# Kernel tuning notes

Hardware: AMD Instinct MI355X
Metric: run time of the kernel (lower is better)

Reference implementation:

```python
import jax, jax.numpy as jnp
from jax import lax

D_MODEL = 1024
BATCH = 8
SEQ = 2048
DEPTH = 1
DEC_BATCH = 128
DEC_SEQ = 8

M_HEADS = 4
M_HEAD_DIM = D_MODEL // M_HEADS
M_WIDTH = M_HEADS * M_HEAD_DIM
CONV_W = 4
G_HEADS = 4
G_DK = D_MODEL // (2 * G_HEADS)
G_DV = D_MODEL // G_HEADS
G_KW = G_HEADS * G_DK
G_VW = G_HEADS * G_DV
G_RANK = 16
G_TAU = 16.0
D_FF = 2816
CHUNK = 64
EPS = 1e-6


IN_SPLITS = (M_WIDTH, M_WIDTH, M_WIDTH, 2 * M_HEADS, G_KW, G_KW, G_VW, G_VW, G_RANK, D_MODEL, D_MODEL)
IN_WIDTH = 3 * M_WIDTH + 2 * M_HEADS + 2 * G_KW + 2 * G_VW + G_RANK + 2 * D_MODEL


def _rmsnorm(x, g):
    xf = x.astype(jnp.float32)
    y = xf * lax.rsqrt(jnp.mean(xf * xf, axis=-1, keepdims=True) + EPS)
    return (y * g.astype(jnp.float32)).astype(x.dtype)


def _head_norm(h, g, dtype):
    y = h * lax.rsqrt(jnp.mean(h * h, axis=-1, keepdims=True) + EPS)
    B, H, T, d = h.shape
    y = y.transpose(0, 2, 1, 3).reshape(B, T, H * d)
    return (y * g.astype(jnp.float32)).astype(dtype)


def _swiglu(h, w_up, w_down):
    a, g = jnp.split(h @ w_up, 2, axis=-1)
    return (jax.nn.silu(g) * a) @ w_down


def _causal_conv(u, buf, w, b):
    full = jnp.concatenate([buf.astype(u.dtype), u], axis=1)
    T = u.shape[1]
    y = b
    for j in range(CONV_W):
        y = y + full[:, j:j + T] * w[j]
    return y, full[:, full.shape[1] - (CONV_W - 1):]


def _chunk_len(T):
    return CHUNK if T % CHUNK == 0 else T


def _to_chunks(a, L):
    B, H, T = a.shape[:3]
    a = a.reshape(B, H, T // L, L, *a.shape[3:])
    return jnp.moveaxis(a, 2, 0)


def _mlstm_scan(q, k, v, ig, lf, C0, n0, m0):
    B, H, T, d = q.shape
    L = _chunk_len(T)
    xs = tuple(_to_chunks(a, L) for a in (q, k, v, ig, lf))
    causal = jnp.tril(jnp.ones((L, L), dtype=bool))

    def step(carry, inp):
        C, n, m = carry
        qb, kb, vb, ib, fb = inp
        b = jnp.cumsum(fb, axis=-1)
        m_t = b + jnp.maximum(m[..., None], lax.cummax(ib - b, axis=2))
        inter = jnp.exp(b + m[..., None] - m_t)
        logD = b[..., :, None] - b[..., None, :] + ib[..., None, :] - m_t[..., :, None]
        Dm = jnp.exp(jnp.where(causal, logD, -jnp.inf))
        s = jnp.einsum('bhtd,bhsd->bhts', qb, kb) * Dm
        num = inter[..., None] * jnp.einsum('bhtd,bhed->bhte', qb, C) + jnp.einsum('bhts,bhse->bhte', s, vb)
        den = inter * jnp.einsum('bhtd,bhd->bht', qb, n) + jnp.sum(s, axis=-1)
        h = num / jnp.maximum(jnp.abs(den), jnp.exp(-m_t))[..., None]
        m_L = m_t[..., -1]
        w = jnp.exp(b[..., -1:] - b + ib - m_L[..., None])
        decay = jnp.exp(b[..., -1] + m - m_L)
        C_new = decay[..., None, None] * C + jnp.einsum('bhs,bhse,bhsd->bhed', w, vb, kb)
        n_new = decay[..., None] * n + jnp.einsum('bhs,bhsd->bhd', w, kb)
        return (C_new, n_new, m_L), h

    (C, n, m), hc = lax.scan(step, (C0, n0, m0), xs)
    h = jnp.moveaxis(hc, 0, 2).reshape(B, H, T, d)
    return h, C, n, m


def _gla_scan(q, k, v, la, S0):
    B, H, T, _ = q.shape
    dv = v.shape[-1]
    L = _chunk_len(T)
    xs = tuple(_to_chunks(a, L) for a in (q, k, v, la))
    causal = jnp.tril(jnp.ones((L, L), dtype=bool))[:, :, None]

    def step(S, inp):
        qb, kb, vb, ab = inp
        A = jnp.cumsum(ab, axis=2)
        inter = jnp.einsum('bhtd,bhde->bhte', qb * jnp.exp(A), S)
        diff = jnp.where(causal, A[:, :, :, None, :] - A[:, :, None, :, :], -jnp.inf)
        att = jnp.einsum('bhtd,bhtsd,bhsd->bhts', qb, jnp.exp(diff), kb)
        o = inter + jnp.einsum('bhts,bhse->bhte', att, vb)
        A_L = A[:, :, -1]
        S_new = jnp.exp(A_L)[..., None] * S + jnp.einsum('bhsd,bhse->bhde', kb * jnp.exp(A_L[:, :, None] - A), vb)
        return S_new, o

    S, oc = lax.scan(step, S0, xs)
    o = jnp.moveaxis(oc, 0, 2).reshape(B, H, T, dv)
    return o, S


def _mixer(h, conv_buf, C0, n0, m0, S0, W, l):
    B, T, _ = h.shape
    dt = h.dtype
    f32 = jnp.float32
    proj = h @ W['w_in'][l]
    idx, acc = [], 0
    for wdt in IN_SPLITS[:-1]:
        acc += wdt
        idx.append(acc)
    u_m, v_m, o_m, if_m, q_g, k_g, v_g, r_g, a_g, g_a, g_b = jnp.split(proj, idx, axis=-1)

    c, conv_new = _causal_conv(u_m, conv_buf, W['conv_w'][l], W['conv_b'][l])
    ch = jax.nn.silu(c).reshape(B, T, M_HEADS, M_HEAD_DIM)
    q = jnp.einsum('bthd,hde->bhte', ch, W['w_mq'][l]).astype(f32)
    k = (jnp.einsum('bthd,hde->bhte', ch, W['w_mk'][l]) * (M_HEAD_DIM ** -0.5)).astype(f32)
    v = v_m.reshape(B, T, M_HEADS, M_HEAD_DIM).transpose(0, 2, 1, 3).astype(f32)
    gates = (if_m.reshape(B, T, 2, M_HEADS) + W['b_if'][l]).astype(f32)
    ig = gates[:, :, 0].transpose(0, 2, 1)
    lf = jax.nn.log_sigmoid(gates[:, :, 1]).transpose(0, 2, 1)
    hm, C, n, m = _mlstm_scan(q, k, v, ig, lf, C0.astype(f32), n0.astype(f32), m0.astype(f32))
    hm = jax.nn.sigmoid(o_m) * _head_norm(hm, W['g_mhead'][l], dt)

    qg = (q_g.reshape(B, T, G_HEADS, G_DK).transpose(0, 2, 1, 3) * (G_DK ** -0.5)).astype(f32)
    kg = k_g.reshape(B, T, G_HEADS, G_DK).transpose(0, 2, 1, 3).astype(f32)
    vg = v_g.reshape(B, T, G_HEADS, G_DV).transpose(0, 2, 1, 3).astype(f32)
    la = jax.nn.log_sigmoid((a_g @ W['w_a2'][l] + W['b_a'][l]).astype(f32)) / G_TAU
    la = la.reshape(B, T, G_HEADS, G_DK).transpose(0, 2, 1, 3)
    og, S = _gla_scan(qg, kg, vg, la, S0.astype(f32))
    og = jax.nn.silu(r_g) * _head_norm(og, W['g_ghead'][l], dt)

    y = jax.nn.sigmoid(g_a) * (hm @ W['w_pa'][l]) + jax.nn.sigmoid(g_b) * (og @ W['w_pb'][l])
    out = y @ W['w_o'][l]
    return out, conv_new.astype(dt), C.astype(dt), n.astype(dt), m.astype(dt), S.astype(dt)


def _trunk(x, st_conv, st_C, st_n, st_m, st_S, W):
    convs, Cs, ns, ms, Ss = [], [], [], [], []
    for l in range(DEPTH):
        x = x + 0.5 * _swiglu(_rmsnorm(x, W['g_ffn1'][l]), W['w_ffn1_up'][l], W['w_ffn1_down'][l])
        mix, cv, C, n, m, S = _mixer(_rmsnorm(x, W['g_mix'][l]), st_conv[l], st_C[l], st_n[l], st_m[l], st_S[l], W, l)
        x = x + mix
        x = x + 0.5 * _swiglu(_rmsnorm(x, W['g_ffn2'][l]), W['w_ffn2_up'][l], W['w_ffn2_down'][l])
        convs.append(cv); Cs.append(C); ns.append(n); ms.append(m); Ss.append(S)
    y = _rmsnorm(x, W['g_final'])
    return y, jnp.stack(convs), jnp.stack(Cs), jnp.stack(ns), jnp.stack(ms), jnp.stack(Ss)


def setup_inputs(seed: int = 0) -> dict:
    key = jax.random.key(seed)
    ks = iter(jax.random.split(key, 40))
    nrm = lambda shape, s: jax.random.normal(next(ks), shape, jnp.float32) * s
    gain = lambda shape: 1.0 + nrm(shape, 0.05)
    f_bias = jnp.linspace(3.0, 6.0, M_HEADS, dtype=jnp.float32)
    b_if = jnp.stack([nrm((DEPTH, M_HEADS), 0.1), f_bias + nrm((DEPTH, M_HEADS), 0.1)], axis=1)
    return {
        "x_prompt": nrm((BATCH, SEQ, D_MODEL), 1.0),
        "x_sample": nrm((DEC_BATCH, DEC_SEQ, D_MODEL), 1.0),
        "state_conv": nrm((DEPTH, DEC_BATCH, CONV_W - 1, M_WIDTH), 1.0),
        "state_mlstm_C": nrm((DEPTH, DEC_BATCH, M_HEADS, M_HEAD_DIM, M_HEAD_DIM), 0.1),
        "state_mlstm_n": nrm((DEPTH, DEC_BATCH, M_HEADS, M_HEAD_DIM), 0.1),
        "state_mlstm_m": nrm((DEPTH, DEC_BATCH, M_HEADS), 1.0),
        "state_gla_S": nrm((DEPTH, DEC_BATCH, G_HEADS, G_DK, G_DV), 0.1),
        "g_ffn1": gain((DEPTH, D_MODEL)),
        "w_ffn1_up": nrm((DEPTH, D_MODEL, 2 * D_FF), D_MODEL ** -0.5),
        "w_ffn1_down": nrm((DEPTH, D_FF, D_MODEL), D_FF ** -0.5),
        "g_mix": gain((DEPTH, D_MODEL)),
        "w_in": nrm((DEPTH, D_MODEL, IN_WIDTH), D_MODEL ** -0.5),
        "conv_w": nrm((DEPTH, CONV_W, M_WIDTH), CONV_W ** -0.5),
        "conv_b": nrm((DEPTH, M_WIDTH), 0.02),
        "w_mq": nrm((DEPTH, M_HEADS, M_HEAD_DIM, M_HEAD_DIM), M_HEAD_DIM ** -0.5),
        "w_mk": nrm((DEPTH, M_HEADS, M_HEAD_DIM, M_HEAD_DIM), M_HEAD_DIM ** -0.5),
        "b_if": b_if,
        "g_mhead": gain((DEPTH, M_WIDTH)),
        "w_a2": nrm((DEPTH, G_RANK, G_KW), G_RANK ** -0.5),
        "b_a": nrm((DEPTH, G_KW), 0.1),
        "g_ghead": gain((DEPTH, G_VW)),
        "w_pa": nrm((DEPTH, M_WIDTH, D_MODEL), M_WIDTH ** -0.5),
        "w_pb": nrm((DEPTH, G_VW, D_MODEL), G_VW ** -0.5),
        "w_o": nrm((DEPTH, D_MODEL, D_MODEL), D_MODEL ** -0.5),
        "g_ffn2": gain((DEPTH, D_MODEL)),
        "w_ffn2_up": nrm((DEPTH, D_MODEL, 2 * D_FF), D_MODEL ** -0.5),
        "w_ffn2_down": nrm((DEPTH, D_FF, D_MODEL), D_FF ** -0.5),
        "g_final": gain((D_MODEL,)),
    }


def reference(x_prompt, x_sample, state_conv, state_mlstm_C, state_mlstm_n, state_mlstm_m, state_gla_S,
              g_ffn1, w_ffn1_up, w_ffn1_down, g_mix, w_in, conv_w, conv_b, w_mq, w_mk, b_if, g_mhead,
              w_a2, b_a, g_ghead, w_pa, w_pb, w_o, g_ffn2, w_ffn2_up, w_ffn2_down, g_final):
    W = {
        'g_ffn1': g_ffn1, 'w_ffn1_up': w_ffn1_up, 'w_ffn1_down': w_ffn1_down, 'g_mix': g_mix,
        'w_in': w_in, 'conv_w': conv_w, 'conv_b': conv_b, 'w_mq': w_mq, 'w_mk': w_mk, 'b_if': b_if,
        'g_mhead': g_mhead, 'w_a2': w_a2, 'b_a': b_a, 'g_ghead': g_ghead, 'w_pa': w_pa, 'w_pb': w_pb,
        'w_o': w_o, 'g_ffn2': g_ffn2, 'w_ffn2_up': w_ffn2_up, 'w_ffn2_down': w_ffn2_down, 'g_final': g_final,
    }
    B = x_prompt.shape[0]
    dt = x_prompt.dtype
    z_conv = jnp.zeros((DEPTH, B, CONV_W - 1, M_WIDTH), dt)
    z_C = jnp.zeros((DEPTH, B, M_HEADS, M_HEAD_DIM, M_HEAD_DIM), dt)
    z_n = jnp.zeros((DEPTH, B, M_HEADS, M_HEAD_DIM), dt)
    z_m = jnp.zeros((DEPTH, B, M_HEADS), dt)
    z_S = jnp.zeros((DEPTH, B, G_HEADS, G_DK, G_DV), dt)
    y_prompt, conv_p, C_p, n_p, m_p, S_p = _trunk(x_prompt, z_conv, z_C, z_n, z_m, z_S, W)
    y_sample, conv_s, C_s, n_s, m_s, S_s = _trunk(x_sample, state_conv, state_mlstm_C, state_mlstm_n,
                                                  state_mlstm_m, state_gla_S, W)
    return (y_prompt, y_sample, conv_p, C_p, n_p, m_p, S_p, conv_s, C_s, n_s, m_s, S_s)
```

## Files before the change

### kernel.hip

```cpp
#include <hip/hip_runtime.h>
#include <cstdio>
#include <cstdint>
#include <hip/hip_cooperative_groups.h>
namespace cg = cooperative_groups;
namespace mk {
#define LAS __attribute__((address_space(3)))
#define GAS __attribute__((address_space(1)))
typedef unsigned short bf16_t;
typedef short bf16x8 __attribute__((ext_vector_type(8)));
typedef float f32x4 __attribute__((ext_vector_type(4)));
typedef float f32x2 __attribute__((ext_vector_type(2)));
typedef unsigned u32x4 __attribute__((ext_vector_type(4)));
typedef unsigned u32x2 __attribute__((ext_vector_type(2)));

constexpr int D = 1024, FF = 2816, T_P = 16384, T_S = 1024, T = T_P + T_S, SEQ = 2048, NB = 8, DEC_B = 128, DEC_T = 8;
constexpr int NH = 4, HD = 256, GDK = 128, GDV = 256, GKW = 512, INW = 8216;
constexpr int NWAVES = 8, NTHR = 512;
constexpr float EPS = 1e-6f;
constexpr int NCH_P = T_P / 64;
constexpr int NGRP = T / 64;

__device__ __forceinline__ unsigned f2bf(float f) { unsigned u = __builtin_bit_cast(unsigned, f); return (u + 0x7fffu + ((u >> 16) & 1u)) >> 16; }
__device__ __forceinline__ unsigned pk2(float lo, float hi) { return f2bf(lo) | (f2bf(hi) << 16); }
__device__ __forceinline__ float bf2f(unsigned short b) { return __builtin_bit_cast(float, (unsigned)b << 16); }
// ... 73 lines not shown
constexpr int BM = 256, BK = 64, HALF = 128, HTB = HALF * BK * 2, STAGE_BYTES = 8 * HTB, NXCD = 8, WGM = 8;
__host__ __device__ __forceinline__ int lds_byte(int r, int c) { const int st = (r >> 4) * 2 + (c >> 5), rr = r & 15, cc = c & 31, ob = rr * 64 + cc * 2; return st * 1024 + (ob ^ (((ob >> 9) & 1) << 5)); }
__host__ __device__ __forceinline__ void stage_rc(int b, int& R, int& C) { const int st = b / 1024, sb = b % 1024, swz = sb ^ (((sb >> 9) & 1) << 5); R = (st >> 1) * 16 + swz / 64; C = (st & 1) * 32 + (swz % 64) / 2; }
__host__ __device__ __forceinline__ int perm32(int rho) { const int n = rho >> 4, i = rho & 15; return 8 * (i >> 2) + 4 * n + (i & 3); }

struct Unit { int pm, pn, seg, z; };
struct Gemm { const bf16_t* A0; const bf16_t* B0; const bf16_t* A1; const bf16_t* B1; int lda, ldb, K, zA, zB; };
struct Sched {
    int nM0, nN0, nM1, nN1, n0, ntot, G, c;
    __device__ void init(int nM0_, int nN0_, int nz0, int nM1_, int nN1_, int nz1, int G_, int c_) { nM0 = nM0_; nN0 = nN0_; nM1 = nM1_; nN1 = nN1_; n0 = nM0 * nN0 * nz0; ntot = n0 + nM1 * nN1 * nz1; G = G_; c = c_; }
    __device__ bool next(int i, Unit& u) const {
        int L = i * G + c; if (L >= ntot) return false;
        int nM = nM0, nN = nN0; u.seg = 0; if (L >= n0) { L -= n0; nM = nM1; nN = nN1; u.seg = 1; }
        const int nwg = nM * nN; u.z = L / nwg; int wgid = L - u.z * nwg;
        { const int q = nwg / NXCD, r = nwg % NXCD, xcd = wgid % NXCD, off = wgid / NXCD; wgid = (xcd < r ? xcd * (q + 1) : r * (q + 1) + (xcd - r) * q) + off; }
        const int nig = WGM * nN, gid = wgid / nig, fm = gid * WGM, gsz = (nM - fm) < WGM ? (nM - fm) : WGM;
        u.pm = fm + ((wgid % nig) % gsz); u.pn = (wgid % nig) / gsz; return true;
    }
};
template <class Epi>
__device__ __forceinline__ void gemm_phase(LAS unsigned char* lds, const Gemm g, const Sched& S, const Epi& E) {
    int tid_ = threadIdx.x; asm volatile("" : "+v"(tid_));
    const int tid = tid_, wid = __builtin_amdgcn_readfirstlane(tid >> 6), lane = tid & 63, wr = wid >> 2, wc = wid & 3, fr = lane & 15, fq = lane >> 4;
    const int K = g.K, nt = K / BK;
    unsigned voffA[2], voffB[2];
#pragma unroll
    for (int i = 0; i < 2; ++i) { int R, C; stage_rc(tid * 16 + i * 8192, R, C); const int Rb = (R & ~31) + perm32(R & 31);
        voffA[i] = (unsigned)(R * g.lda + C) * 2u; voffB[i] = (unsigned)(Rb * g.ldb + C) * 2u; }
    const size_t kstep = (size_t)(BK * 2);
    const size_t hstepA = (size_t)HALF * g.lda * 2, hstepB = (size_t)HALF * g.ldb * 2;
    const unsigned ldsw = (unsigned)wid * 1024u;
    const int aoff = lds_byte(wr * 64 + fr, fq * 8), boff = lds_byte(wc * 32 + fr, fq * 8);
#define PG8_SA(b, h) (((b) * 2 + (h)) * HTB)
#define PG8_SB(b, h) ((4 + (b) * 2 + (h)) * HTB)
#define PG8_STAGE(bufoff, gbase, voff) do { _Pragma("unroll") for (int _i = 0; _i < 2; ++_i) \
        __builtin_amdgcn_global_load_lds((const unsigned*)((const char*)(gbase) + (voff)[_i]), (LAS unsigned*)(lds + (bufoff) + ldsw + _i * 8192), 16, 0, 0); } while (0)
#define PG8_LDA(dst, b, h) do { _Pragma("unroll") for (int m = 0; m < 4; ++m) _Pragma("unroll") for (int k = 0; k < 2; ++k) dst[m][k] = *(const LAS bf16x8*)(lds + PG8_SA(b, h) + aoff + m * 2048 + k * 1024); } while (0)
#define PG8_LDB(dst, b, h) do { _Pragma("unroll") for (int n = 0; n < 2; ++n) _Pragma("unroll") for (int k = 0; k < 2; ++k) dst[n][k] = *(const LAS bf16x8*)(lds + PG8_SB(b, h) + boff + n * 2048 + k * 1024); } while (0)
#define PG8_MMA(ai, bj, At, Bt) do { __builtin_amdgcn_s_setprio(1); _Pragma("unroll") for (int m = 0; m < 4; ++m) _Pragma("unroll") for (int n = 0; n < 2; ++n) _Pragma("unroll") for (int k = 0; k < 2; ++k) \
        acc[ai][bj][m][n] = __builtin_amdgcn_mfma_f32_16x16x32_bf16(Bt[n][k], At[m][k], acc[ai][bj][m][n], 0, 0, 0); __builtin_amdgcn_s_setprio(0); } while (0)
#define PG8_WAIT_V(n) asm volatile("s_waitcnt vmcnt(" #n ")" ::: "memory")
#define PG8_WAIT_L(n) asm volatile("s_waitcnt lgkmcnt(" #n ")" ::: "memory")
#define PG8_BAR __builtin_amdgcn_s_barrier()
#define PG8_SCHED __builtin_amdgcn_sched_barrier(0)
#define PG8_ABASE(u) ((const char*)((u).seg ? g.A1 : g.A0) + ((size_t)(u).z * g.zA) * 2 + (size_t)(u).pm * 2 * hstepA)
#define PG8_BBASE(u) ((const char*)((u).seg ? g.B1 : g.B0) + ((size_t)(u).z * g.zB) * 2 + (size_t)(u).pn * 2 * hstepB)
    Unit cur, nxt; int ui = 0;
// ... 12 lines not shown
    PG8_STAGE(PG8_SB(0, 0), cB, voffB); PG8_STAGE(PG8_SB(0, 1), cB + hstepB, voffB); PG8_STAGE(PG8_SA(0, 0), cA, voffA); PG8_STAGE(PG8_SA(0, 1), cA + hstepA, voffA);
    if (wr == 1) PG8_BAR;
    PG8_WAIT_V(2); PG8_BAR;
    PG8_STAGE(PG8_SB(1, 0), cB + kstep, voffB); PG8_STAGE(PG8_SA(1, 0), cA + kstep, voffA); PG8_STAGE(PG8_SB(1, 1), cB + hstepB + kstep, voffB);
    PG8_WAIT_V(6); PG8_BAR;
    for (;;) {
        const bool has_next = S.next(ui + 1, nxt);
        const char* nA = has_next ? PG8_ABASE(nxt) : cA; const char* nB = has_next ? PG8_BBASE(nxt) : cB;
        for (int t = 0; t < nt; t += 2) {
            const bool last = (t == nt - 2);
            const char* a1 = cA + (size_t)(t + 1) * kstep;
            const char* a2 = last ? nA : cA + (size_t)(t + 2) * kstep; const char* b2 = last ? nB : cB + (size_t)(t + 2) * kstep;
            const char* a3 = a2 + kstep; const char* b3 = b2 + kstep;
            PG8_LDB(B0, 0, 0); PG8_LDB(B1, 0, 1); PG8_SCHED; PG8_LDA(At, 0, 0); PG8_STAGE(PG8_SA(1, 1), a1 + hstepA, voffA);
            PG8_WAIT_V(8); PG8_WAIT_L(0); PG8_BAR; PG8_MMA(0, 0, At, B0); PG8_MMA(0, 1, At, B1); PG8_BAR; PG8_SCHED;
            PG8_LDA(At, 0, 1); PG8_STAGE(PG8_SB(0, 0), b2, voffB); PG8_STAGE(PG8_SB(0, 1), b2 + hstepB, voffB); PG8_STAGE(PG8_SA(0, 0), a2, voffA);
            PG8_WAIT_V(8); PG8_WAIT_L(0); PG8_BAR; PG8_MMA(1, 0, At, B0); PG8_MMA(1, 1, At, B1); PG8_BAR; PG8_SCHED;
            PG8_LDB(B0, 1, 0); PG8_LDB(B1, 1, 1); PG8_SCHED; PG8_LDA(At, 1, 0); PG8_STAGE(PG8_SA(0, 1), a2 + hstepA, voffA);
            PG8_WAIT_V(8); PG8_WAIT_L(0); PG8_BAR; PG8_MMA(0, 0, At, B0); PG8_MMA(0, 1, At, B1); PG8_BAR; PG8_SCHED;
            PG8_LDA(At, 1, 1); PG8_STAGE(PG8_SB(1, 0), b3, voffB); PG8_STAGE(PG8_SB(1, 1), b3 + hstepB, voffB); PG8_STAGE(PG8_SA(1, 0), a3, voffA);
            PG8_WAIT_V(8); PG8_WAIT_L(0); PG8_BAR; PG8_MMA(1, 0, At, B0); PG8_MMA(1, 1, At, B1); PG8_BAR; PG8_SCHED;
        }
        if (wr == 0) PG8_BAR;
        E(acc, cur, wr, wc, fr, fq);
        if (!has_next) break;
#pragma unroll
        for (int a = 0; a < 2; ++a)
#pragma unroll
            for (int b = 0; b < 2; ++b)
#pragma unroll
                for (int m = 0; m < 4; ++m)
#pragma unroll
                    for (int n = 0; n < 2; ++n) acc[a][b][m][n] = (f32x4){0.f, 0.f, 0.f, 0.f};
        cur = nxt; cA = nA; cB = nB; ++ui;
        if (wr == 1) PG8_BAR;
    }
    PG8_WAIT_V(0);
    PG8_BAR;
#undef PG8_SA
#undef PG8_SB
#undef PG8_STAGE
#undef PG8_LDA
#undef PG8_LDB
#undef PG8_MMA
#undef PG8_WAIT_V
#undef PG8_WAIT_L
#undef PG8_BAR
// ... 95 lines not shown
        f32x4 v[2][4];
#pragma unroll
        for (int r = 0; r < 2; ++r) { const int m = m0 + r; const float* xrow = m < T_P ? p.in[0] + (size_t)m * D : p.in[1] + (size_t)(m - T_P) * D; const f32x4* xr = (const f32x4*)xrow + lane;
#pragma unroll
            for (int j = 0; j < 4; ++j) v[r][j] = xr[64 * j]; }
#pragma unroll
        for (int r = 0; r < 2; ++r) { const int m = m0 + r; float s = 0.f;
#pragma unroll
            for (int j = 0; j < 4; ++j) s += (v[r][j].x * v[r][j].x + v[r][j].y * v[r][j].y) + (v[r][j].z * v[r][j].z + v[r][j].w * v[r][j].w);
            s = wave_sum(s);
            u32x2* o8 = (u32x2*)(XB + (size_t)m * D) + lane;
#pragma unroll
            for (int j = 0; j < 4; ++j) { u32x2 w; w.x = pk2(v[r][j].x, v[r][j].y); w.y = pk2(v[r][j].z, v[r][j].w); o8[64 * j] = w; }
            if (lane < 16) SSQ[(size_t)m * 16 + lane] = lane == 0 ? s : 0.f; }
    }
}
__device__ __forceinline__ float row_rs(const float* SSQ, int row) {
    const f32x4* q = (const f32x4*)(SSQ + (size_t)row * 16); const f32x4 a = q[0], b = q[1], c = q[2], d = q[3];
    const float s = ((a.x + a.y) + (a.z + a.w)) + ((b.x + b.y) + (b.z + b.w)) + ((c.x + c.y) + (c.z + c.w)) + ((d.x + d.y) + (d.z + d.w));
    return 1.f / sqrtf(s * (1.f / D) + EPS);
}

typedef pg8::Unit Unit;
#define EPI_ARGS const f32x4 (&acc)[2][2][4][2], const Unit& u, int wr, int wc, int fr, int fq
struct EpiUp { const float* SSQ; bf16_t* ACT;
    __device__ __forceinline__ void operator()(EPI_ARGS) const {
        const int row0 = u.pm * 256 + wr * 64 + fr, col0 = u.pn * 128 + wc * 32 + 8 * fq;
#pragma unroll
        for (int ai = 0; ai < 2; ++ai)
#pragma unroll
            for (int m = 0; m < 4; ++m) { const int row = row0 + ai * 128 + m * 16; const float rs = row_rs(SSQ, row); u32x4 w; unsigned* wp = (unsigned*)&w;
#pragma unroll
                for (int n = 0; n < 2; ++n) { const f32x4 a = acc[ai][0][m][n] * rs, g = acc[ai][1][m][n] * rs;
                    wp[2 * n] = pk2(silu_(g[0]) * a[0], silu_(g[1]) * a[1]); wp[2 * n + 1] = pk2(silu_(g[2]) * a[2], silu_(g[3]) * a[3]); }
                *(u32x4*)(ACT + (size_t)row * FF + col0) = w; }
    }
};
template <bool WB> struct EpiRes { const float* xi_p; const float* xi_s; float* xo; bf16_t* XBo; float* SSQ; float alpha;
    __device__ __forceinline__ void operator()(EPI_ARGS) const {
        const int row0 = u.pm * 256 + wr * 64 + fr; const float* xi = u.pm < T_P / 256 ? xi_p : xi_s;
#pragma unroll
        for (int ai = 0; ai < 2; ++ai)
#pragma unroll
            for (int m = 0; m < 4; ++m) { const int row = row0 + ai * 128 + m * 16; float ss = 0.f;
#pragma unroll
                for (int bj = 0; bj < 2; ++bj) { const int col = u.pn * 256 + bj * 128 + wc * 32 + 8 * fq; const size_t off = (size_t)row * D + col;
                    const f32x4 x0 = *(const f32x4*)(xi + off), x1 = *(const f32x4*)(xi + off + 4);
                    const f32x4 y0 = x0 + acc[ai][bj][m][0] * alpha, y1 = x1 + acc[ai][bj][m][1] * alpha;
                    *(f32x4*)(xo + off) = y0; *(f32x4*)(xo + off + 4) = y1;
                    ss += (y0[0] * y0[0] + y0[1] * y0[1]) + (y0[2] * y0[2] + y0[3] * y0[3]) + (y1[0] * y1[0] + y1[1] * y1[1]) + (y1[2] * y1[2] + y1[3] * y1[3]);
                    if (WB) { u32x4 w; w.x = pk2(y0[0], y0[1]); w.y = pk2(y0[2], y0[3]); w.z = pk2(y1[0], y1[1]); w.w = pk2(y1[2], y1[3]); *(u32x4*)(XBo + off) = w; } }
                ss += __shfl_xor(ss, 16); ss += __shfl_xor(ss, 32);
                if (fq == 0) SSQ[(size_t)row * 16 + u.pn * 4 + wc] = ss; }
    }
};
struct EpiIn { const float* SSQ; bf16_t *U, *SIGO, *QG, *KG, *SILUR, *SIGA, *SIGB, *VT; float* GATES;
    __device__ __forceinline__ void operator()(EPI_ARGS) const {
        if (u.seg == 0) {
            const int row0 = u.pm * 256 + wr * 64 + fr; const int pn = u.pn;
            bf16_t* dst; int ld, cb, act;
            if (pn < 4) { dst = U; ld = D; cb = pn * 256; act = 0; } else if (pn < 8) { dst = SIGO; ld = D; cb = (pn - 4) * 256; act = 1; }
            else if (pn < 10) { dst = QG; ld = GKW; cb = (pn - 8) * 256; act = 0; } else if (pn < 12) { dst = KG; ld = GKW; cb = (pn - 10) * 256; act = 0; }
            else if (pn < 16) { dst = SILUR; ld = D; cb = (pn - 12) * 256; act = 2; } else if (pn < 20) { dst = SIGA; ld = D; cb = (pn - 16) * 256; act = 1; }
            else { dst = SIGB; ld = D; cb = (pn - 20) * 256; act = 1; }
#pragma unroll
            for (int ai = 0; ai < 2; ++ai)
#pragma unroll
                for (int m = 0; m < 4; ++m) { const int row = row0 + ai * 128 + m * 16; const float rs = row_rs(SSQ, row);
                    if (pn == 24) { if (wc == 0) { *(f32x4*)(GATES + (size_t)row * 32 + 8 * fq) = acc[ai][0][m][0] * rs; *(f32x4*)(GATES + (size_t)row * 32 + 8 * fq + 4) = acc[ai][0][m][1] * rs; } continue; }
#pragma unroll
                    for (int bj = 0; bj < 2; ++bj) { f32x4 v0 = acc[ai][bj][m][0] * rs, v1 = acc[ai][bj][m][1] * rs;
                        if (act == 1) { for (int i = 0; i < 4; ++i) { v0[i] = sigmoid_(v0[i]); v1[i] = sigmoid_(v1[i]); } }
                        else if (act == 2) { for (int i = 0; i < 4; ++i) { v0[i] = silu_(v0[i]); v1[i] = silu_(v1[i]); } }
                        u32x4 w; w.x = pk2(v0[0], v0[1]); w.y = pk2(v0[2], v0[3]); w.z = pk2(v1[0], v1[1]); w.w = pk2(v1[2], v1[3]);
                        *(u32x4*)(dst + (size_t)row * ld + cb + bj * 128 + wc * 32 + 8 * fq) = w; } }
        } else {
            const int vrow0 = u.pm * 256 + wr * 64 + fr;
            float rs[2][8];
#pragma unroll
            for (int bj = 0; bj < 2; ++bj)
#pragma unroll
                for (int j = 0; j < 8; ++j) rs[bj][j] = row_rs(SSQ, u.pn * 256 + bj * 128 + wc * 32 + 8 * fq + j);
#pragma unroll
            for (int ai = 0; ai < 2; ++ai)
#pragma unroll
                for (int m = 0; m < 4; ++m) { const int vr = vrow0 + ai * 128 + m * 16;
#pragma unroll
                    for (int bj = 0; bj < 2; ++bj) { const f32x4 a0 = acc[ai][bj][m][0], a1 = acc[ai][bj][m][1]; u32x4 w;
                        w.x = pk2(a0[0] * rs[bj][0], a0[1] * rs[bj][1]); w.y = pk2(a0[2] * rs[bj][2], a0[3] * rs[bj][3]); w.z = pk2(a1[0] * rs[bj][4], a1[1] * rs[bj][5]); w.w = pk2(a1[2] * rs[bj][6], a1[3] * rs[bj][7]);
                        *(u32x4*)(VT + (size_t)vr * T + u.pn * 256 + bj * 128 + wc * 32 + 8 * fq) = w; } }
        }
    }
};
struct EpiQK { bf16_t *Q, *K, *KT;
    __device__ __forceinline__ void operator()(EPI_ARGS) const {
        const int row0 = u.pm * 256 + wr * 64 + fr;
#pragma unroll
        for (int ai = 0; ai < 2; ++ai)
#pragma unroll
            for (int m = 0; m < 4; ++m) { const int row = row0 + ai * 128 + m * 16;
#pragma unroll
                for (int bj = 0; bj < 2; ++bj) { const f32x4 v0 = acc[ai][bj][m][0], v1 = acc[ai][bj][m][1]; const int cc = bj * 128 + wc * 32 + 8 * fq;
                    u32x4 w; w.x = pk2(v0[0], v0[1]); w.y = pk2(v0[2], v0[3]); w.z = pk2(v1[0], v1[1]); w.w = pk2(v1[2], v1[3]);
                    if (u.seg == 0) *(u32x4*)((u.pn == 0 ? Q : K) + (size_t)row * D + u.z * 256 + cc) = w;
                    else *(u32x4*)(KT + (size_t)(u.z * 256 + row) * T + u.pn * 256 + cc) = w; } }
    }
};
template <int MODE> struct EpiMerge { const bf16_t* G; float* YT; bf16_t* Y;
    __device__ __forceinline__ void operator()(EPI_ARGS) const {
        const int row0 = u.pm * 256 + wr * 64 + fr;
#pragma unroll
        for (int ai = 0; ai < 2; ++ai)
#pragma unroll
            for (int m = 0; m < 4; ++m) { const int row = row0 + ai * 128 + m * 16;
#pragma unroll
                for (int bj = 0; bj < 2; ++bj) { const size_t off = (size_t)row * D + u.pn * 256 + bj * 128 + wc * 32 + 8 * fq;
                    const u32x4 gw = *(const u32x4*)(G + off);
                    f32x4 g0 = {bflo(gw.x), bfhi(gw.x), bflo(gw.y), bfhi(gw.y)}, g1 = {bflo(gw.z), bfhi(gw.z), bflo(gw.w), bfhi(gw.w)};
                    f32x4 y0 = g0 * acc[ai][bj][m][0], y1 = g1 * acc[ai][bj][m][1];
                    if (MODE == 0) { *(f32x4*)(YT + off) = y0; *(f32x4*)(YT + off + 4) = y1; }
                    else { y0 += *(const f32x4*)(YT + off); y1 += *(const f32x4*)(YT + off + 4);
                        u32x4 w; w.x = pk2(y0[0], y0[1]); w.y = pk2(y0[2], y0[3]); w.z = pk2(y1[0], y1[1]); w.w = pk2(y1[2], y1[3]); *(u32x4*)(Y + off) = w; } } }
    }
};
constexpr size_t SC_STRIDE = (size_t)NH * T;
__device__ __forceinline__ void p4_conv(const P& p, size_t gtid, size_t gsz) {
    const bf16_t* U = DOP(const bf16_t, DO_U); bf16_t* CH = DOP(bf16_t, DO_CH);
    const float* cw = p.in[12]; const float* cb = p.in[13]; const float* stc = p.in[2];
    for (size_t idx = gtid; idx < (size_t)T * 128; idx += gsz) {
        const int row = (int)(idx >> 7), c8 = (int)(idx & 127) * 8;
        int t, Tl, seq; if (row < T_P) { t = row & (SEQ - 1); Tl = SEQ; seq = row >> 11; } else { t = (row - T_P) & 7; Tl = DEC_T; seq = (row - T_P) >> 3; }
        float a[8]; { const f32x4 b0 = *(const f32x4*)(cb + c8), b1 = *(const f32x4*)(cb + c8 + 4); a[0] = b0[0]; a[1] = b0[1]; a[2] = b0[2]; a[3] = b0[3]; a[4] = b1[0]; a[5] = b1[1]; a[6] = b1[2]; a[7] = b1[3]; }
        u32x4 ucur = {0u, 0u, 0u, 0u};
#pragma unroll
        for (int j = 0; j < 4; ++j) { const int tt = t - 3 + j; float uv[8];
            if (tt >= 0) { const u32x4 w = *(const u32x4*)(U + (size_t)(row - 3 + j) * D + c8); if (j == 3) ucur = w;
                uv[0] = bflo(w.x); uv[1] = bfhi(w.x); uv[2] = bflo(w.y); uv[3] = bfhi(w.y); uv[4] = bflo(w.z); uv[5] = bfhi(w.z); uv[6] = bflo(w.w); uv[7] = bfhi(w.w); }
            else if (row >= T_P) { const float* s = stc + ((size_t)seq * 3 + (3 + tt)) * D + c8; const f32x4 s0 = *(const f32x4*)s, s1 = *(const f32x4*)(s + 4);
                uv[0] = s0[0]; uv[1] = s0[1]; uv[2] = s0[2]; uv[3] = s0[3]; uv[4] = s1[0]; uv[5] = s1[1]; uv[6] = s1[2]; uv[7] = s1[3]; }
            else { for (int i = 0; i < 8; ++i) uv[i] = 0.f; }
            const f32x4 w0 = *(const f32x4*)(cw + j * D + c8), w1 = *(const f32x4*)(cw + j * D + c8 + 4);
            a[0] += uv[0] * w0[0]; a[1] += uv[1] * w0[1]; a[2] += uv[2] * w0[2]; a[3] += uv[3] * w0[3]; a[4] += uv[4] * w1[0]; a[5] += uv[5] * w1[1]; a[6] += uv[6] * w1[2]; a[7] += uv[7] * w1[3]; }
        u32x4 o; o.x = pk2(silu_(a[0]), silu_(a[1])); o.y = pk2(silu_(a[2]), silu_(a[3])); o.z = pk2(silu_(a[4]), silu_(a[5])); o.w = pk2(silu_(a[6]), silu_(a[7]));
        *(u32x4*)(CH + (size_t)row * D + c8) = o;
        if (t >= Tl - 3) { float* co = (row < T_P ? p.out + O_CONVP : p.out + O_CONVS) + ((size_t)seq * 3 + (t - (Tl - 3))) * D + c8;
            *(f32x4*)co = (f32x4){bflo(ucur.x), bfhi(ucur.x), bflo(ucur.y), bfhi(ucur.y)}; *(f32x4*)(co + 4) = (f32x4){bflo(ucur.z), bfhi(ucur.z), bflo(ucur.w), bfhi(ucur.w)}; }
    }
}
__device__ __forceinline__ void p4_gates(const P& p, LAS unsigned char* lds, int bid, int tid) {
    const float* GATES = WSP(const float, M_GATES); float* SC = WSP(float, M_SC); const float* bif = p.in[16];
    const int lane = tid & 63, w = __builtin_amdgcn_readfirstlane(tid >> 6);
    if (bid < 32) {
        const int b = bid >> 2, h = bid & 3; LAS float* sum = (LAS float*)lds; LAS float* mp = sum + 64;
        const float bi = bif[h], bfg = bif[NH + h]; float a[4], bb[4], cm[4];
#pragma unroll
        for (int j = 0; j < 4; ++j) { const int c = 4 * w + j, row = b * SEQ + c * 64 + lane;
            const float gi = GATES[(size_t)row * 32 + h] + bi, gf = GATES[(size_t)row * 32 + NH + h] + bfg;
            float x = logsigmoid_(gf);
#pragma unroll
            for (int o = 1; o < 64; o <<= 1) { const float y = __shfl_up(x, o, 64); if (lane >= o) x += y; }
            float m = gi - x; a[j] = m;
#pragma unroll
            for (int o = 1; o < 64; o <<= 1) { const float y = __shfl_up(m, o, 64); if (lane >= o) m = fmaxf(m, y); }
            bb[j] = x; cm[j] = m; if (lane == 63) { sum[2 * c] = x; sum[2 * c + 1] = m; } }
        __syncthreads();
// ... 277 lines not shown
#endif
__device__ __forceinline__ void p5_scan(const P& p, LAS unsigned char* lds, int bid, int G, unsigned* counter, int parts) {
    if (parts & 1) for (int it = bid; it < 192; it += G) {
        if (it < 128) scan_prompt<true>(p, lds, it >> 4, (it >> 2) & 3, it & 3);
        else { const int i = it - 128; scan_prompt<false>(p, lds, i >> 3, (i >> 1) & 3, i & 1); }
    }
    LAS int* slot = (LAS int*)(lds + 140 * 1024);
    if (parts & 2) for (;;) {
        if (threadIdx.x == 0) *slot = (int)atomicAdd(counter, 1u);
        SBAR();
        const int it = *slot;
        SBAR();
        if (it >= 1024) break;
        if (it < 512) sample_ml(p, lds, it >> 2, it & 3); else sample_gla(p, lds, (it - 512) >> 2, it & 3);
    }
}
__device__ __forceinline__ void p5b_norm(const P& p, int gw, int NGW, int lane) {
    const bf16_t* HN = WSP(const bf16_t, WS_HN); const bf16_t* OG = WSP(const bf16_t, WS_XBF); const bf16_t* SIGO = WSP(const bf16_t, S_SIGO); const bf16_t* SILUR = WSP(const bf16_t, S_SILUR);
    bf16_t* HM = WSP(bf16_t, A_Q); bf16_t* OGN = WSP(bf16_t, A_K); const float* DEN = WSP(const float, M_DEN);
    const int h = lane >> 4, c0 = h * 256 + (lane & 15) * 16;
    float gm[16], gg[16];
#pragma unroll
    for (int i = 0; i < 16; ++i) { gm[i] = p.in[17][c0 + i]; gg[i] = p.in[20][c0 + i]; }
    for (int row = gw; row < T; row += NGW) {
#pragma unroll
        for (int br = 0; br < 2; ++br) {
            const bf16_t* src = (br == 0 ? HN : OG) + (size_t)row * D + c0; const bf16_t* gsrc = (br == 0 ? SIGO : SILUR) + (size_t)row * D + c0;
            const u32x4 a = *(const u32x4*)src, b = *(const u32x4*)(src + 8), ga = *(const u32x4*)gsrc, gb = *(const u32x4*)(gsrc + 8);
            float v[16] = {bflo(a.x), bfhi(a.x), bflo(a.y), bfhi(a.y), bflo(a.z), bfhi(a.z), bflo(a.w), bfhi(a.w), bflo(b.x), bfhi(b.x), bflo(b.y), bfhi(b.y), bflo(b.z), bfhi(b.z), bflo(b.w), bfhi(b.w)};
            float gt[16] = {bflo(ga.x), bfhi(ga.x), bflo(ga.y), bfhi(ga.y), bflo(ga.z), bfhi(ga.z), bflo(ga.w), bfhi(ga.w), bflo(gb.x), bfhi(gb.x), bflo(gb.y), bfhi(gb.y), bflo(gb.z), bfhi(gb.z), bflo(gb.w), bfhi(gb.w)};
            float ss = 0.f;
#pragma unroll
            for (int i = 0; i < 16; ++i) ss += v[i] * v[i];
            ss += __shfl_xor(ss, 1); ss += __shfl_xor(ss, 2); ss += __shfl_xor(ss, 4); ss += __shfl_xor(ss, 8);
            float extra = EPS; if (br == 0) { const float dn = DEN[(size_t)row * 4 + h]; extra = EPS * dn * dn; }
            const float sc = 1.f / sqrtf(ss * (1.f / 256.f) + extra);
            unsigned o[8];
#pragma unroll
            for (int i = 0; i < 8; ++i) { const float g0 = br == 0 ? gm[2 * i] : gg[2 * i], g1 = br == 0 ? gm[2 * i + 1] : gg[2 * i + 1]; o[i] = pk2(gt[2 * i] * g0 * v[2 * i] * sc, gt[2 * i + 1] * g1 * v[2 * i + 1] * sc); }
            bf16_t* dst = (br == 0 ? HM : OGN) + (size_t)row * D + c0;
            *(u32x4*)dst = (u32x4){o[0], o[1], o[2], o[3]}; *(u32x4*)(dst + 8) = (u32x4){o[4], o[5], o[6], o[7]};
        }
    }
}
__device__ __forceinline__ void p10_final(const P& p, int gw, int NGW, int lane) {
    const f32x4* g4 = (const f32x4*)p.in[27] + lane; f32x4 g[4];
#pragma unroll
    for (int j = 0; j < 4; ++j) g[j] = g4[64 * j];
    for (int row = gw; row < T; row += NGW) {
        f32x4* xr = (f32x4*)(p.out + (size_t)row * D) + lane; f32x4 v[4]; float s = 0.f;
#pragma unroll
        for (int j = 0; j < 4; ++j) { v[j] = xr[64 * j]; s += (v[j].x * v[j].x + v[j].y * v[j].y) + (v[j].z * v[j].z + v[j].w * v[j].w); }
        const float rs = 1.f / sqrtf(wave_sum(s) * (1.f / D) + EPS);
#pragma unroll
        for (int j = 0; j < 4; ++j) xr[64 * j] = v[j] * rs * g[j];
    }
}
constexpr int LDS_BYTES = 147456;
constexpr int CW_CNT = 64;
constexpr int CW_BAR = 1024;
constexpr int CTL_ZERO_BYTES = 32768;
#ifndef MK_PH_LO
#define MK_PH_LO 0
#endif
#ifndef MK_PH_HI
#define MK_PH_HI 99
#endif
#ifndef MK_REP
#define MK_REP 0
#endif
__global__ void __launch_bounds__(NTHR, 2) mk_fwd(P p) {
    cg::grid_group grid = cg::this_grid();
    extern __shared__ __attribute__((aligned(16))) unsigned char lds_raw[];
    LAS unsigned char* lds = (LAS unsigned char*)lds_raw;
    const int bid = blockIdx.x, G = gridDim.x, NGW = G * NWAVES; const size_t gsz = (size_t)G * NTHR;
    if (threadIdx.x < 4) ((LAS unsigned*)(lds + 140 * 1024 + 16))[threadIdx.x] = 0u;
    __syncthreads();
    const XcdBarrier xbar = xcd_barrier_post((unsigned*)(p.ws + WS_CTL) + CW_BAR, (volatile LAS unsigned*)(lds + 140 * 1024 + 16));
#define GRID_BAR() xcd_barrier(xbar)
#define TIDX() int tid = threadIdx.x; asm volatile("" : "+v"(tid)); const int lane = tid & 63, wave = __builtin_amdgcn_readfirstlane(tid >> 6), gw = bid * NWAVES + wave; const size_t gtid = (size_t)bid * NTHR + tid; (void)lane; (void)gw; (void)gtid
    float* SSQ = WSP(float, M_SSQ); float* XRES = p.out;
    bf16_t* XBF = WSP(bf16_t, WS_XBF); bf16_t* ACT = WSP(bf16_t, WS_ACT);
    constexpr int NM = T / 256;
#define PH(k) (MK_PH_LO <= (k) && (k) <= MK_PH_HI)
#define PHASE_BEGIN(k) for (int rep_ = 0; rep_ <= ((MK_REP >> (k)) & 1); ++rep_) { if (rep_) GRID_BAR(); if (PH(k)) {
#define PHASE_END } }
    PHASE_BEGIN(0) TIDX(); p0_prologue(p, lds, gw, NGW, wave, lane); PHASE_END
    grid.sync();
    PHASE_BEGIN(1) pg8::Gemm g{XBF, WSP(bf16_t, W_UP1), nullptr, nullptr, D, D, D, 0, 0}; pg8::Sched S; S.init(NM, 2 * FF / 256, 1, 0, 0, 0, G, bid);
        EpiUp E{SSQ, ACT}; pg8::gemm_phase(lds, g, S, E); PHASE_END
    GRID_BAR();
    PHASE_BEGIN(2) pg8::Gemm g{ACT, WSP(bf16_t, W_DN1), nullptr, nullptr, FF, FF, FF, 0, 0}; pg8::Sched S; S.init(NM, D / 256, 1, 0, 0, 0, G, bid);
        EpiRes<true> E{p.in[0], p.in[1] - (size_t)T_P * D, XRES, XBF, SSQ, 0.5f}; pg8::gemm_phase(lds, g, S, E); PHASE_END
    GRID_BAR();
    PHASE_BEGIN(3) const bf16_t* Wi = WSP(bf16_t, W_IN); pg8::Gemm g{XBF, Wi, Wi + (size_t)6400 * D, XBF, D, D, D, 0, 0}; pg8::Sched S; S.init(NM, 25, 1, 8, NM, 1, G, bid);
        EpiIn E{SSQ, DOP(bf16_t, DO_U), WSP(bf16_t, S_SIGO), DOP(bf16_t, DO_QG), DOP(bf16_t, DO_KG), WSP(bf16_t, S_SILUR), WSP(bf16_t, S_SIGA), WSP(bf16_t, S_SIGB), WSP(bf16_t, WS_VT), WSP(float, M_GATES)};
        pg8::gemm_phase(lds, g, S, E); PHASE_END
    GRID_BAR();
    PHASE_BEGIN(4) TIDX(); p4_gates(p, lds, bid, tid); p4_gla(p, bid, G, tid); p4_conv(p, gtid, gsz); PHASE_END
    GRID_BAR();
    PHASE_BEGIN(5) const bf16_t* Wqk = WSP(bf16_t, W_QK); const bf16_t* CH = DOP(bf16_t, DO_CH); pg8::Gemm g{CH, Wqk, Wqk + (size_t)256 * D, CH, D, D, 256, 256, 256}; pg8::Sched S; S.init(NM, 2, 4, 1, NM, 4, G, bid);
        EpiQK E{WSP(bf16_t, A_Q), WSP(bf16_t, A_K), WSP(bf16_t, WS_KT)}; pg8::gemm_phase(lds, g, S, E); PHASE_END
    GRID_BAR();
    PHASE_BEGIN(6) p5_scan(p, lds, bid, G, (unsigned*)(p.ws + WS_CTL) + CW_CNT + rep_, rep_ ? MK_SCAN_PARTS : 3); PHASE_END
    GRID_BAR();
    PHASE_BEGIN(7) TIDX(); p5b_norm(p, gw, NGW, lane); PHASE_END
    GRID_BAR();
    PHASE_BEGIN(8) pg8::Sched S; S.init(NM, D / 256, 1, 0, 0, 0, G, bid); float* YT = WSP(float, WS_VT); bf16_t* Y = WSP(bf16_t, WS_KT);
        { pg8::Gemm g{WSP(bf16_t, A_Q), WSP(bf16_t, W_PA), nullptr, nullptr, D, D, D, 0, 0}; EpiMerge<0> E{WSP(bf16_t, S_SIGA), YT, Y}; pg8::gemm_phase(lds, g, S, E); }
        { pg8::Gemm g{WSP(bf16_t, A_K), WSP(bf16_t, W_PB), nullptr, nullptr, D, D, D, 0, 0}; EpiMerge<1> E{WSP(bf16_t, S_SIGB), YT, Y}; pg8::gemm_phase(lds, g, S, E); } PHASE_END
    GRID_BAR();
    PHASE_BEGIN(9) pg8::Gemm g{WSP(bf16_t, WS_KT), WSP(bf16_t, W_O), nullptr, nullptr, D, D, D, 0, 0}; pg8::Sched S; S.init(NM, D / 256, 1, 0, 0, 0, G, bid);
        EpiRes<true> E{XRES, XRES, XRES, XBF, SSQ, 1.0f}; pg8::gemm_phase(lds, g, S, E); PHASE_END
    GRID_BAR();
    PHASE_BEGIN(10) pg8::Gemm g{XBF, WSP(bf16_t, W_UP2), nullptr, nullptr, D, D, D, 0, 0}; pg8::Sched S; S.init(NM, 2 * FF / 256, 1, 0, 0, 0, G, bid);
        EpiUp E{SSQ, ACT}; pg8::gemm_phase(lds, g, S, E); PHASE_END
    GRID_BAR();
    PHASE_BEGIN(11) pg8::Gemm g{ACT, WSP(bf16_t, W_DN2), nullptr, nullptr, FF, FF, FF, 0, 0}; pg8::Sched S; S.init(NM, D / 256, 1, 0, 0, 0, G, bid);
        EpiRes<false> E{XRES, XRES, XRES, XBF, SSQ, 0.5f}; pg8::gemm_phase(lds, g, S, E); PHASE_END
    GRID_BAR();
#ifdef MK_EXTRA_SYNCS
    for (int i_ = 0; i_ < MK_EXTRA_SYNCS; ++i_) GRID_BAR();
// ... 32 lines not shown
```

Measured before the change: 1.960 ms.

## Precompute RMSNorm row scales in LDS, hoist conv weights, tweak unrolls and work split

Before the Up and In epilogues, the first 256 threads of each tile reduce the 16 partial sums of squares per row and write one rsqrt per row into LDS. The epilogue then reads a single float instead of redoing the 16-element reduction per access. The depthwise conv phase now loads its weights and bias into registers once per thread, iterates over rows with a fixed column, and leaves the last 16 blocks out of the conv work. The change also adds unroll-by-2 pragmas on two norm loops and a nounroll on the phase-repeat loop, and forces K into a scalar register. These changes target redundant global loads and ALU work, at the cost of an extra barrier per tile and higher register pressure.

```diff
diff --git a/kernel.hip b/kernel.hip
--- a/kernel.hip
+++ b/kernel.hip
@@ -119,7 +119,8 @@
 __device__ __forceinline__ void gemm_phase(LAS unsigned char* lds, const Gemm g, const Sched& S, const Epi& E) {
     int tid_ = threadIdx.x; asm volatile("" : "+v"(tid_));
     const int tid = tid_, wid = __builtin_amdgcn_readfirstlane(tid >> 6), lane = tid & 63, wr = wid >> 2, wc = wid & 3, fr = lane & 15, fq = lane >> 4;
-    const int K = g.K, nt = K / BK;
+    int K_ = g.K; asm volatile("" : "+s"(K_));
+    const int K = K_, nt = K / BK;
     unsigned voffA[2], voffB[2];
 #pragma unroll
     for (int i = 0; i < 2; ++i) { int R, C; stage_rc(tid * 16 + i * 8192, R, C); const int Rb = (R & ~31) + perm32(R & 31);
@@ -178,7 +179,13 @@
             PG8_WAIT_V(8); PG8_WAIT_L(0); PG8_BAR; PG8_MMA(1, 0, At, B0); PG8_MMA(1, 1, At, B1); PG8_BAR; PG8_SCHED;
         }
         if (wr == 0) PG8_BAR;
-        E(acc, cur, wr, wc, fr, fq);
+        if constexpr (Epi::NEEDS_RS) {
+            if (tid < 256) { const float* q_ = E.SSQ + (size_t)((cur.seg ? cur.pn : cur.pm) * 256 + tid) * 16; const f32x4 a_ = *(const f32x4*)q_, b_ = *(const f32x4*)(q_ + 4), c_ = *(const f32x4*)(q_ + 8), d_ = *(const f32x4*)(q_ + 12);
+                const float s_ = ((a_.x + a_.y) + (a_.z + a_.w)) + ((b_.x + b_.y) + (b_.z + b_.w)) + ((c_.x + c_.y) + (c_.z + c_.w)) + ((d_.x + d_.y) + (d_.z + d_.w));
+                ((LAS float*)(lds + STAGE_BYTES))[tid] = 1.f / sqrtf(s_ * (1.f / 1024.f) + 1e-6f); }
+            PG8_WAIT_L(0); PG8_BAR; asm volatile("" ::: "memory");
+        }
+        E(acc, cur, wr, wc, fr, fq, (const LAS float*)(lds + STAGE_BYTES));
         if (!has_next) break;
 #pragma unroll
         for (int a = 0; a < 2; ++a)
@@ -320,21 +327,21 @@
 }
 
 typedef pg8::Unit Unit;
-#define EPI_ARGS const f32x4 (&acc)[2][2][4][2], const Unit& u, int wr, int wc, int fr, int fq
-struct EpiUp { const float* SSQ; bf16_t* ACT;
+#define EPI_ARGS const f32x4 (&acc)[2][2][4][2], const Unit& u, int wr, int wc, int fr, int fq, const LAS float* rst
+struct EpiUp { static constexpr bool NEEDS_RS = true; const float* SSQ; bf16_t* ACT;
     __device__ __forceinline__ void operator()(EPI_ARGS) const {
         const int row0 = u.pm * 256 + wr * 64 + fr, col0 = u.pn * 128 + wc * 32 + 8 * fq;
 #pragma unroll
         for (int ai = 0; ai < 2; ++ai)
 #pragma unroll
-            for (int m = 0; m < 4; ++m) { const int row = row0 + ai * 128 + m * 16; const float rs = row_rs(SSQ, row); u32x4 w; unsigned* wp = (unsigned*)&w;
+            for (int m = 0; m < 4; ++m) { const int row = row0 + ai * 128 + m * 16; const float rs = rst[wr * 64 + fr + ai * 128 + m * 16]; u32x4 w; unsigned* wp = (unsigned*)&w;
 #pragma unroll
                 for (int n = 0; n < 2; ++n) { const f32x4 a = acc[ai][0][m][n] * rs, g = acc[ai][1][m][n] * rs;
                     wp[2 * n] = pk2(silu_(g[0]) * a[0], silu_(g[1]) * a[1]); wp[2 * n + 1] = pk2(silu_(g[2]) * a[2], silu_(g[3]) * a[3]); }
                 *(u32x4*)(ACT + (size_t)row * FF + col0) = w; }
     }
 };
-template <bool WB> struct EpiRes { const float* xi_p; const float* xi_s; float* xo; bf16_t* XBo; float* SSQ; float alpha;
+template <bool WB> struct EpiRes { static constexpr bool NEEDS_RS = false; const float* xi_p; const float* xi_s; float* xo; bf16_t* XBo; float* SSQ; float alpha;
     __device__ __forceinline__ void operator()(EPI_ARGS) const {
         const int row0 = u.pm * 256 + wr * 64 + fr; const float* xi = u.pm < T_P / 256 ? xi_p : xi_s;
 #pragma unroll
@@ -352,7 +359,7 @@
                 if (fq == 0) SSQ[(size_t)row * 16 + u.pn * 4 + wc] = ss; }
     }
 };
-struct EpiIn { const float* SSQ; bf16_t *U, *SIGO, *QG, *KG, *SILUR, *SIGA, *SIGB, *VT; float* GATES;
+struct EpiIn { static constexpr bool NEEDS_RS = true; const float* SSQ; bf16_t *U, *SIGO, *QG, *KG, *SILUR, *SIGA, *SIGB, *VT; float* GATES;
     __device__ __forceinline__ void operator()(EPI_ARGS) const {
         if (u.seg == 0) {
             const int row0 = u.pm * 256 + wr * 64 + fr; const int pn = u.pn;
@@ -364,7 +371,7 @@
 #pragma unroll
             for (int ai = 0; ai < 2; ++ai)
 #pragma unroll
-                for (int m = 0; m < 4; ++m) { const int row = row0 + ai * 128 + m * 16; const float rs = row_rs(SSQ, row);
+                for (int m = 0; m < 4; ++m) { const int row = row0 + ai * 128 + m * 16; const float rs = rst[wr * 64 + fr + ai * 128 + m * 16];
                     if (pn == 24) { if (wc == 0) { *(f32x4*)(GATES + (size_t)row * 32 + 8 * fq) = acc[ai][0][m][0] * rs; *(f32x4*)(GATES + (size_t)row * 32 + 8 * fq + 4) = acc[ai][0][m][1] * rs; } continue; }
 #pragma unroll
                     for (int bj = 0; bj < 2; ++bj) { f32x4 v0 = acc[ai][bj][m][0] * rs, v1 = acc[ai][bj][m][1] * rs;
@@ -378,7 +385,7 @@
 #pragma unroll
             for (int bj = 0; bj < 2; ++bj)
 #pragma unroll
-                for (int j = 0; j < 8; ++j) rs[bj][j] = row_rs(SSQ, u.pn * 256 + bj * 128 + wc * 32 + 8 * fq + j);
+                for (int j = 0; j < 8; ++j) rs[bj][j] = rst[bj * 128 + wc * 32 + 8 * fq + j];
 #pragma unroll
             for (int ai = 0; ai < 2; ++ai)
 #pragma unroll
@@ -390,7 +397,7 @@
         }
     }
 };
-struct EpiQK { bf16_t *Q, *K, *KT;
+struct EpiQK { static constexpr bool NEEDS_RS = false; bf16_t *Q, *K, *KT;
     __device__ __forceinline__ void operator()(EPI_ARGS) const {
         const int row0 = u.pm * 256 + wr * 64 + fr;
 #pragma unroll
@@ -404,7 +411,7 @@
                     else *(u32x4*)(KT + (size_t)(u.z * 256 + row) * T + u.pn * 256 + cc) = w; } }
     }
 };
-template <int MODE> struct EpiMerge { const bf16_t* G; float* YT; bf16_t* Y;
+template <int MODE> struct EpiMerge { static constexpr bool NEEDS_RS = false; const bf16_t* G; float* YT; bf16_t* Y;
     __device__ __forceinline__ void operator()(EPI_ARGS) const {
         const int row0 = u.pm * 256 + wr * 64 + fr;
 #pragma unroll
@@ -425,10 +432,17 @@
 __device__ __forceinline__ void p4_conv(const P& p, size_t gtid, size_t gsz) {
     const bf16_t* U = DOP(const bf16_t, DO_U); bf16_t* CH = DOP(bf16_t, DO_CH);
     const float* cw = p.in[12]; const float* cb = p.in[13]; const float* stc = p.in[2];
-    for (size_t idx = gtid; idx < (size_t)T * 128; idx += gsz) {
-        const int row = (int)(idx >> 7), c8 = (int)(idx & 127) * 8;
+    const int c8 = (int)(gtid & 127) * 8; const int rstep = (int)(gsz >> 7);
+    float wt[4][8], bs[8];
+#pragma unroll
+    for (int j = 0; j < 4; ++j) { const f32x4 w0 = *(const f32x4*)(cw + j * D + c8), w1 = *(const f32x4*)(cw + j * D + c8 + 4); wt[j][0] = w0[0]; wt[j][1] = w0[1]; wt[j][2] = w0[2]; wt[j][3] = w0[3]; wt[j][4] = w1[0]; wt[j][5] = w1[1]; wt[j][6] = w1[2]; wt[j][7] = w1[3]; }
+    { const f32x4 b0 = *(const f32x4*)(cb + c8), b1 = *(const f32x4*)(cb + c8 + 4); bs[0] = b0[0]; bs[1] = b0[1]; bs[2] = b0[2]; bs[3] = b0[3]; bs[4] = b1[0]; bs[5] = b1[1]; bs[6] = b1[2]; bs[7] = b1[3]; }
+#pragma unroll 2
+    for (int row = (int)(gtid >> 7); row < T; row += rstep) {
         int t, Tl, seq; if (row < T_P) { t = row & (SEQ - 1); Tl = SEQ; seq = row >> 11; } else { t = (row - T_P) & 7; Tl = DEC_T; seq = (row - T_P) >> 3; }
-        float a[8]; { const f32x4 b0 = *(const f32x4*)(cb + c8), b1 = *(const f32x4*)(cb + c8 + 4); a[0] = b0[0]; a[1] = b0[1]; a[2] = b0[2]; a[3] = b0[3]; a[4] = b1[0]; a[5] = b1[1]; a[6] = b1[2]; a[7] = b1[3]; }
+        float a[8];
+#pragma unroll
+        for (int i = 0; i < 8; ++i) a[i] = bs[i];
         u32x4 ucur = {0u, 0u, 0u, 0u};
 #pragma unroll
         for (int j = 0; j < 4; ++j) { const int tt = t - 3 + j; float uv[8];
@@ -436,9 +450,11 @@
                 uv[0] = bflo(w.x); uv[1] = bfhi(w.x); uv[2] = bflo(w.y); uv[3] = bfhi(w.y); uv[4] = bflo(w.z); uv[5] = bfhi(w.z); uv[6] = bflo(w.w); uv[7] = bfhi(w.w); }
             else if (row >= T_P) { const float* s = stc + ((size_t)seq * 3 + (3 + tt)) * D + c8; const f32x4 s0 = *(const f32x4*)s, s1 = *(const f32x4*)(s + 4);
                 uv[0] = s0[0]; uv[1] = s0[1]; uv[2] = s0[2]; uv[3] = s0[3]; uv[4] = s1[0]; uv[5] = s1[1]; uv[6] = s1[2]; uv[7] = s1[3]; }
-            else { for (int i = 0; i < 8; ++i) uv[i] = 0.f; }
-            const f32x4 w0 = *(const f32x4*)(cw + j * D + c8), w1 = *(const f32x4*)(cw + j * D + c8 + 4);
-            a[0] += uv[0] * w0[0]; a[1] += uv[1] * w0[1]; a[2] += uv[2] * w0[2]; a[3] += uv[3] * w0[3]; a[4] += uv[4] * w1[0]; a[5] += uv[5] * w1[1]; a[6] += uv[6] * w1[2]; a[7] += uv[7] * w1[3]; }
+            else {
+#pragma unroll
+                for (int i = 0; i < 8; ++i) uv[i] = 0.f; }
+#pragma unroll
+            for (int i = 0; i < 8; ++i) a[i] += uv[i] * wt[j][i]; }
         u32x4 o; o.x = pk2(silu_(a[0]), silu_(a[1])); o.y = pk2(silu_(a[2]), silu_(a[3])); o.z = pk2(silu_(a[4]), silu_(a[5])); o.w = pk2(silu_(a[6]), silu_(a[7]));
         *(u32x4*)(CH + (size_t)row * D + c8) = o;
         if (t >= Tl - 3) { float* co = (row < T_P ? p.out + O_CONVP : p.out + O_CONVS) + ((size_t)seq * 3 + (t - (Tl - 3))) * D + c8;
@@ -762,6 +778,7 @@
     float gm[16], gg[16];
 #pragma unroll
     for (int i = 0; i < 16; ++i) { gm[i] = p.in[17][c0 + i]; gg[i] = p.in[20][c0 + i]; }
+#pragma unroll 2
     for (int row = gw; row < T; row += NGW) {
 #pragma unroll
         for (int br = 0; br < 2; ++br) {
@@ -787,6 +804,7 @@
     const f32x4* g4 = (const f32x4*)p.in[27] + lane; f32x4 g[4];
 #pragma unroll
     for (int j = 0; j < 4; ++j) g[j] = g4[64 * j];
+#pragma unroll 2
     for (int row = gw; row < T; row += NGW) {
         f32x4* xr = (f32x4*)(p.out + (size_t)row * D) + lane; f32x4 v[4]; float s = 0.f;
 #pragma unroll
@@ -823,7 +841,7 @@
     bf16_t* XBF = WSP(bf16_t, WS_XBF); bf16_t* ACT = WSP(bf16_t, WS_ACT);
     constexpr int NM = T / 256;
 #define PH(k) (MK_PH_LO <= (k) && (k) <= MK_PH_HI)
-#define PHASE_BEGIN(k) for (int rep_ = 0; rep_ <= ((MK_REP >> (k)) & 1); ++rep_) { if (rep_) GRID_BAR(); if (PH(k)) {
+#define PHASE_BEGIN(k) _Pragma("nounroll") for (int rep_ = 0; rep_ <= ((MK_REP >> (k)) & 1); ++rep_) { if (rep_) GRID_BAR(); if (PH(k)) {
 #define PHASE_END } }
     PHASE_BEGIN(0) TIDX(); p0_prologue(p, lds, gw, NGW, wave, lane); PHASE_END
     grid.sync();
@@ -837,7 +855,7 @@
         EpiIn E{SSQ, DOP(bf16_t, DO_U), WSP(bf16_t, S_SIGO), DOP(bf16_t, DO_QG), DOP(bf16_t, DO_KG), WSP(bf16_t, S_SILUR), WSP(bf16_t, S_SIGA), WSP(bf16_t, S_SIGB), WSP(bf16_t, WS_VT), WSP(float, M_GATES)};
         pg8::gemm_phase(lds, g, S, E); PHASE_END
     GRID_BAR();
-    PHASE_BEGIN(4) TIDX(); p4_gates(p, lds, bid, tid); p4_gla(p, bid, G, tid); p4_conv(p, gtid, gsz); PHASE_END
+    PHASE_BEGIN(4) TIDX(); p4_gates(p, lds, bid, tid); p4_gla(p, bid, G, tid); { const int ncb = G > 32 ? G - 16 : G; if (bid < ncb) p4_conv(p, gtid, (size_t)ncb * NTHR); } PHASE_END
     GRID_BAR();
     PHASE_BEGIN(5) const bf16_t* Wqk = WSP(bf16_t, W_QK); const bf16_t* CH = DOP(bf16_t, DO_CH); pg8::Gemm g{CH, Wqk, Wqk + (size_t)256 * D, CH, D, D, 256, 256, 256}; pg8::Sched S; S.init(NM, 2, 4, 1, NM, 4, G, bid);
         EpiQK E{WSP(bf16_t, A_Q), WSP(bf16_t, A_K), WSP(bf16_t, WS_KT)}; pg8::gemm_phase(lds, g, S, E); PHASE_END
```

Measured after the change: 1.887 ms. 3.7% less time.
